# Optimization experiments

Hardware: AMD Instinct MI355X
Metric: run time of the kernel (lower is better)

The kernel has to match this reference:

```python
import jax, jax.numpy as jnp
from jax import lax

D_MODEL = 1024
BATCH = 8
SEQ = 4096
DEPTH = 4

GRID_W = 64
CTX_LEN = 256
HEAD_DIM = 64
A_HEADS = 6
A_W = A_HEADS * HEAD_DIM
W_LORA = 64
A_LORA = 64
G_LORA = 128
A_COLS = 3 * A_W + W_LORA + A_LORA + G_LORA
B_GROUPS = 4
B_W = B_GROUPS * HEAD_DIM
CHUNK = 128
B_COLS = 2 * B_W
C_HEADS = 6
C_KV_HEADS = 2
C_GROUP = C_HEADS // C_KV_HEADS
C_W = C_HEADS * HEAD_DIM
C_KV_W = C_KV_HEADS * HEAD_DIM
C_COLS = C_W + 2 * C_KV_W
Q_BLOCK = 128
ROPE_THETA = 10000.0
ROPE_PAIRS = HEAD_DIM // 4
MIX_W = A_W + B_W + C_W
IN_COLS = A_COLS + B_COLS + C_COLS
D_FF = -(-8 * D_MODEL // (3 * 256)) * 256
NORM_EPS = 1e-6
GN_EPS = 64e-5


def rmsnorm(x, g):
    xf = x.astype(jnp.float32)
    y = xf * lax.rsqrt(jnp.mean(xf * xf, axis=-1, keepdims=True) + NORM_EPS)
    return (y * g.astype(jnp.float32)).astype(x.dtype)


def modulate(h, shift, scale):
    return h * (1 + scale) + shift


def swiglu(h, w1, w2):
    gate, up = jnp.split(h @ w1, 2, axis=-1)
    return (jax.nn.silu(gate) * up) @ w2


def short_conv3(z, w):
    zp = jnp.pad(z, ((0, 0), (1, 1), (0, 0)))
    return zp[:, :-2] * w[0] + zp[:, 1:-1] * w[1] + zp[:, 2:] * w[2]


def rope1d(x, ang):
    half = x.shape[-1] // 2
    cos = jnp.cos(ang).astype(x.dtype)
    sin = jnp.sin(ang).astype(x.dtype)
    x1, x2 = x[..., :half], x[..., half:]
    return jnp.concatenate([x1 * cos - x2 * sin, x2 * cos + x1 * sin], axis=-1)


def rope2d(x, ang_row, ang_col):
    half = HEAD_DIM // 2
    return jnp.concatenate([rope1d(x[..., :half], ang_row[None, :, None, :]),
                            rope1d(x[..., half:], ang_col[None, :, None, :])], axis=-1)


def heads(t):
    return t.reshape(t.shape[:-1] + (t.shape[-1] // HEAD_DIM, HEAD_DIM))


def rwkv_prepare(zA, conv, w0, w_up, a0, a_up, g_up, k_k, k_a):
    zA = short_conv3(zA, conv)
    r, k, v, wd, ad, gd = jnp.split(
        zA, [A_W, 2 * A_W, 3 * A_W, 3 * A_W + W_LORA, 3 * A_W + W_LORA + A_LORA], axis=-1)
    w_pre = (w0[:, None, None, :] + jnp.einsum('btr,drc->dbtc', jnp.tanh(wd), w_up)).astype(jnp.float32)
    decay = jnp.exp(-jnp.exp(-jax.nn.softplus(-w_pre) - 0.5))
    a = jax.nn.sigmoid(a0[:, None, None, :] + jnp.einsum('btr,drc->dbtc', ad, a_up))
    g = jax.nn.sigmoid(gd) @ g_up
    kk = heads(k * k_k).astype(jnp.float32)
    kk = kk / jnp.maximum(jnp.sqrt(jnp.sum(kk * kk, axis=-1, keepdims=True)), 1e-12)
    k_dir = k[None] * (1 + (a - 1) * k_a)
    return heads(r), heads(decay), heads(k_dir), heads(v), kk, heads(a), g


def _two_dirs(fwd, bwd):
    return jnp.moveaxis(jnp.stack([fwd, jnp.flip(bwd, axis=1)]).astype(jnp.float32), 2, 0)


def rwkv_scan(r, decay, k_dir, v, kk, a, state0):
    def step(S, inp):
        r_t, w_t, k_t, v_t, kk_t, a_t = inp
        sa = jnp.einsum('dbhij,dbhj->dbhi', S, -kk_t)
        S = S * w_t[..., None, :] + sa[..., :, None] * (kk_t * a_t)[..., None, :] + v_t[..., :, None] * k_t[..., None, :]
        return S, jnp.einsum('dbhij,dbhj->dbhi', S, r_t)
    xs = (_two_dirs(r, r), _two_dirs(decay[0], decay[1]), _two_dirs(k_dir[0], k_dir[1]),
          _two_dirs(v, v), _two_dirs(kk, kk), _two_dirs(a[0], a[1]))
    S, y = lax.scan(step, state0, xs)
    y = jnp.moveaxis(y, 0, 2)
    return y[0] + jnp.flip(y[1], axis=1), S


def rwkv_output(y_sum, r, k_dir, v, g, r_k, ln_g, ln_b, dtype):
    mu = jnp.mean(y_sum, axis=-1, keepdims=True)
    var = jnp.mean(jnp.square(y_sum - mu), axis=-1, keepdims=True)
    yn = ((y_sum - mu) * lax.rsqrt(var + GN_EPS)).reshape(y_sum.shape[:2] + (A_W,))
    yn = yn * ln_g.astype(jnp.float32) + ln_b.astype(jnp.float32)
    bonus = jnp.sum((r[None] * k_dir * r_k).astype(jnp.float32), axis=(0, -1))[..., None] * v.astype(jnp.float32)
    out = (yn + bonus.reshape(yn.shape)) * g.astype(jnp.float32)
    return out.astype(dtype)


def spatial_gate(zB, norm_g, sg_w, sg_b):
    zB = jax.nn.gelu(zB)
    u, v = jnp.split(zB, 2, axis=-1)
    n_b, t = v.shape[:2]
    v = rmsnorm(v.reshape(n_b, t, B_GROUPS, HEAD_DIM), norm_g.reshape(B_GROUPS, HEAD_DIM))
    v = v.reshape(n_b, t // CHUNK, CHUNK, B_GROUPS, HEAD_DIM)
    mixed = jnp.einsum('gpq,bnqgc->bnpgc', sg_w, v) + sg_b.T[:, :, None]
    return u * mixed.reshape(n_b, t, B_W)


def _split_qkv(zC):
    q, k, v = jnp.split(zC, [C_W, C_W + C_KV_W], axis=-1)
    return heads(q), heads(k), heads(v)


def _attend(q, keys, vals):
    s = jnp.einsum('bqhgd,bkhd->bhgqk', q, keys).astype(jnp.float32) * (HEAD_DIM ** -0.5)
    p = jax.nn.softmax(s, axis=-1).astype(vals.dtype)
    return jnp.einsum('bhgqk,bkhd->bqhgd', p, vals)


def gqa_attention(zC, zCc, q_g, k_g, ang_row, ang_col, need_ctx_out):
    q, k, v = _split_qkv(zC)
    qc, kc, vc = _split_qkv(zCc)
    q = rope2d(rmsnorm(q, q_g), ang_row, ang_col)
    k = rope2d(rmsnorm(k, k_g), ang_row, ang_col)
    kc = rmsnorm(kc, k_g)
    k_all = jnp.concatenate([k, kc], axis=1)
    v_all = jnp.concatenate([v, vc], axis=1)
    n_b, t = q.shape[:2]
    qb = q.reshape(n_b, t // Q_BLOCK, Q_BLOCK, C_KV_HEADS, C_GROUP, HEAD_DIM).swapaxes(0, 1)
    o = lax.map(lambda qblk: _attend(qblk, k_all, v_all), qb)
    o = o.swapaxes(0, 1).reshape(n_b, t, C_W)
    oc = None
    if need_ctx_out:
        qc = rmsnorm(qc, q_g).reshape(qc.shape[:2] + (C_KV_HEADS, C_GROUP, HEAD_DIM))
        oc = _attend(qc, kc, vc).reshape(qc.shape[:2] + (C_W,))
    return o, oc


def hybrid_layer(x, xc, c_act, cc_act, ang_row, ang_col, need_ctx_out,
                 n1, n2, ada_w, ada_b, w_in, conv, w0, w_up, a0, a_up, g_up, k_k, k_a, r_k,
                 ln_g, ln_b, sg_norm, sg_w, sg_b, q_g, k_g, w_out, w1, w2):
    sh1, sc1, g1, sh2, sc2, g2 = jnp.split((c_act @ ada_w + ada_b)[:, None, :], 6, axis=-1)
    shc1, scc1, gc1, shc2, scc2, gc2 = jnp.split(cc_act @ ada_w + ada_b, 6, axis=-1)
    z = modulate(rmsnorm(x, n1), sh1, sc1) @ w_in
    zc = modulate(rmsnorm(xc, n1), shc1, scc1) @ w_in
    zA, zB, zC = jnp.split(z, [A_COLS, A_COLS + B_COLS], axis=-1)
    zAc, zBc, zCc = jnp.split(zc, [A_COLS, A_COLS + B_COLS], axis=-1)

    pa = (conv, w0, w_up, a0, a_up, g_up, k_k, k_a)
    rc, dc, kdc, vcc, kkc, ac, gcA = rwkv_prepare(zAc, *pa)
    state0 = jnp.zeros((2, x.shape[0], A_HEADS, HEAD_DIM, HEAD_DIM), jnp.float32)
    yc, state_ctx = rwkv_scan(rc, dc, kdc, vcc, kkc, ac, state0)
    r, d, kd, v, kk, a, gA = rwkv_prepare(zA, *pa)
    y, _ = rwkv_scan(r, d, kd, v, kk, a, state_ctx)
    oA = rwkv_output(y, r, kd, v, gA, r_k, ln_g, ln_b, x.dtype)
    oB = spatial_gate(zB, sg_norm, sg_w, sg_b)
    oC, oCc = gqa_attention(zC, zCc, q_g, k_g, ang_row, ang_col, need_ctx_out)

    x = x + g1 * (jnp.concatenate([oA, oB, oC], axis=-1) @ w_out)
    x = x + g2 * swiglu(modulate(rmsnorm(x, n2), sh2, sc2), w1, w2)
    if need_ctx_out:
        oAc = rwkv_output(yc, rc, kdc, vcc, gcA, r_k, ln_g, ln_b, xc.dtype)
        oBc = spatial_gate(zBc, sg_norm, sg_w, sg_b)
        xc = xc + gc1 * (jnp.concatenate([oAc, oBc, oCc], axis=-1) @ w_out)
        xc = xc + gc2 * swiglu(modulate(rmsnorm(xc, n2), shc2, scc2), w1, w2)
    return x, xc


def setup_inputs(seed: int = 0) -> dict:
    key = jax.random.key(seed)
    ks = jax.random.split(key, 32)
    f32 = jnp.float32

    def nrm(k, shape, scale):
        return jax.random.normal(k, shape, f32) * scale

    conv_base = jnp.array([0.25, 0.8, 0.25], f32)[None, :, None]
    return {
        "x": nrm(ks[0], (BATCH, SEQ, D_MODEL), 1.0),
        "c": nrm(ks[1], (BATCH, D_MODEL), 1.0),
        "ctx": nrm(ks[2], (BATCH, CTX_LEN, D_MODEL), 1.0),
        "c_ctx": nrm(ks[3], (D_MODEL,), 1.0),
        "norm1_g": 1.0 + nrm(ks[4], (DEPTH, D_MODEL), 0.05),
        "norm2_g": 1.0 + nrm(ks[5], (DEPTH, D_MODEL), 0.05),
        "ada_w": nrm(ks[6], (DEPTH, D_MODEL, 6 * D_MODEL), 0.5 * D_MODEL ** -0.5),
        "ada_b": nrm(ks[7], (DEPTH, 6 * D_MODEL), 0.02),
        "w_in": nrm(ks[8], (DEPTH, D_MODEL, IN_COLS), D_MODEL ** -0.5),
        "rwkv_conv": conv_base + nrm(ks[9], (DEPTH, 3, A_COLS), 0.05),
        "rwkv_w0": jax.random.uniform(ks[10], (DEPTH, 2, A_W), f32, -5.0, 0.5),
        "rwkv_w_up": nrm(ks[11], (DEPTH, 2, W_LORA, A_W), 0.5 * W_LORA ** -0.5),
        "rwkv_a0": nrm(ks[12], (DEPTH, 2, A_W), 0.5),
        "rwkv_a_up": nrm(ks[13], (DEPTH, 2, A_LORA, A_W), 0.5 * A_LORA ** -0.5),
        "rwkv_g_up": nrm(ks[14], (DEPTH, G_LORA, A_W), G_LORA ** -0.5),
        "rwkv_k_k": 0.85 + nrm(ks[15], (DEPTH, A_W), 0.05),
        "rwkv_k_a": 1.0 + nrm(ks[16], (DEPTH, A_W), 0.05),
        "rwkv_r_k": nrm(ks[17], (DEPTH, A_HEADS, HEAD_DIM), 0.1),
        "rwkv_ln_g": 1.0 + nrm(ks[18], (DEPTH, A_W), 0.05),
        "rwkv_ln_b": nrm(ks[19], (DEPTH, A_W), 0.02),
        "sg_norm_g": 1.0 + nrm(ks[20], (DEPTH, B_W), 0.05),
        "sg_w": nrm(ks[21], (DEPTH, B_GROUPS, CHUNK, CHUNK), CHUNK ** -0.5),
        "sg_b": 1.0 + nrm(ks[22], (DEPTH, B_GROUPS, CHUNK), 0.05),
        "q_norm_g": 1.0 + nrm(ks[23], (DEPTH, HEAD_DIM), 0.05),
        "k_norm_g": 1.0 + nrm(ks[24], (DEPTH, HEAD_DIM), 0.05),
        "w_out": nrm(ks[25], (DEPTH, MIX_W, D_MODEL), MIX_W ** -0.5),
        "ffn_w1": nrm(ks[26], (DEPTH, D_MODEL, 2 * D_FF), D_MODEL ** -0.5),
        "ffn_w2": nrm(ks[27], (DEPTH, D_FF, D_MODEL), D_FF ** -0.5),
        "final_norm_g": 1.0 + nrm(ks[28], (D_MODEL,), 0.05),
    }


def reference(x, c, ctx, c_ctx, norm1_g, norm2_g, ada_w, ada_b, w_in, rwkv_conv, rwkv_w0, rwkv_w_up,
              rwkv_a0, rwkv_a_up, rwkv_g_up, rwkv_k_k, rwkv_k_a, rwkv_r_k, rwkv_ln_g, rwkv_ln_b,
              sg_norm_g, sg_w, sg_b, q_norm_g, k_norm_g, w_out, ffn_w1, ffn_w2, final_norm_g):
    n_tok = x.shape[1]
    ROWS = n_tok // GRID_W
    row = jnp.repeat(jnp.arange(ROWS, dtype=jnp.float32), GRID_W)
    col = jnp.tile(jnp.arange(GRID_W, dtype=jnp.float32), ROWS)
    inv_freq = ROPE_THETA ** (-jnp.arange(ROPE_PAIRS, dtype=jnp.float32) / ROPE_PAIRS)
    ang_row = row[:, None] * inv_freq[None, :]
    ang_col = col[:, None] * inv_freq[None, :]
    c_act = jax.nn.silu(c)
    cc_act = jax.nn.silu(c_ctx)
# ... rest of the reference not shown
```

## Files before the change

### kernel.hip

```cpp
#include <hip/hip_runtime.h>
#include <hip/hip_bf16.h>
#include <hip/hip_cooperative_groups.h>
#include <cstdio>
namespace cg = cooperative_groups;

typedef __attribute__((ext_vector_type(8))) short bf16x8;
typedef __attribute__((ext_vector_type(4))) float f32x4;
typedef unsigned short u16;
typedef __attribute__((ext_vector_type(2))) float float2v;

#define DEV __device__ __forceinline__
DEV int tid_l() { int t = threadIdx.x; asm volatile("" : "+v"(t)); return t; }
DEV int bid_l() { int b = blockIdx.x; asm volatile("" : "+s"(b)); return b; }

constexpr int DM = 1024, NBATCH = 8, SEQ = 4096, DEPTH = 4, CTXL = 256;
constexpr int MC = NBATCH * CTXL;
constexpr int ML = NBATCH * SEQ;
constexpr int MT = MC + ML;
constexpr int INC = 2560, DFF = 2816;
constexpr int NMT = MT / 128;
#ifndef PROBE_MASK
#define PROBE_MASK 0
#endif
#define SCAN_REP 1
// ... 635 lines not shown
          *(float4*)(dst + c) = o;
          ssq += o.x * o.x + o.y * o.y + o.z * o.z + o.w * o.w;
          if (gx.aout) {
            *(uint2*)(gx.aout + (size_t)r * DM + c) =
                make_uint2(pk2(o.x * gm[ni].x, o.y * gm[ni].y), pk2(o.z * gm[ni].z, o.w * gm[ni].w));
          }
        }
        ssq += __shfl_xor(ssq, 16);
        ssq += __shfl_xor(ssq, 32);
        if (quad == 0) {
          const float old_ = unsafeAtomicAdd(gx.rss_acc + r, ssq);
          asm volatile("" ::"v"(old_));
        }
        __builtin_amdgcn_sched_barrier(0);
      }
    } else {
      const int hc0 = (en0 >> 1) + wc * 32;
#pragma unroll
      for (int mi = 0; mi < 4; ++mi) {
        const int r = em0 + wr * 64 + mi * 16 + l15;
#pragma unroll
        for (int pp = 0; pp < 2; ++pp) {
          float hv[4];
#pragma unroll
          for (int j = 0; j < 4; ++j) hv[j] = siluf_(acc[mi][2 * pp][j]) * acc[mi][2 * pp + 1][j];
          *(uint2*)(p.h + (size_t)r * DFF + hc0 + pp * 16 + quad * 4) = make_uint2(pk2(hv[0], hv[1]), pk2(hv[2], hv[3]));
        }
        __builtin_amdgcn_sched_barrier(0);
      }
    }
  }
}
#undef G_GL
#undef G_LS
#undef G_COMPUTE
#undef G_MAP

template <int LPR>
DEV float red_lpr(float v) {
  v += dppf<0xB1>(v);
  v += dppf<0x4E>(v);
  if (LPR >= 8) v += dppf<0x141>(v);
  if (LPR >= 16) v += dppf<0x140>(v);
  return v;
}

constexpr int SCAN_LPR = 8;
constexpr int SCAN_RPB = 256 / SCAN_LPR;
constexpr int SCAN_NPART = 64 / SCAN_RPB;
constexpr int SCAN_JL = 64 / SCAN_LPR;
constexpr int SCAN_ITEMS = 96 * SCAN_NPART;

DEV float red8_sum(float v) {
  v += dppf<0xB1>(v);
  v += dppf<0x4E>(v);
  v += dppf<0x141>(v);
  return v;
}
DEV float tanh_fast(float x) {
  float e = __expf(2.f * x);
  return 1.f - 2.f * __builtin_amdgcn_rcpf(1.f + e);
}

struct ChunkPos { int len, rowbase, tlo; };
DEV ChunkPos chunk_pos(int c, int d, int b) {
  ChunkPos cp;
  const int s0 = c * 16;
  int pos0;
  if (s0 < 256) { cp.len = 256; pos0 = s0; cp.rowbase = b * 256; }
  else { cp.len = 4096; pos0 = s0 - 256; cp.rowbase = MC + b * 4096; }
  cp.tlo = d ? (cp.len - 16 - pos0) : pos0;
  return cp;
}

constexpr int SC_R = 0, SC_KD = 12288, SC_V = 24576, SC_W = 30720, SC_KA = 38912, SC_NKK = 47104;

DEV void cvt8(const uint4 u, float4& lo, float4& hi) {
  lo.x = __uint_as_float(u.x << 16); lo.y = __uint_as_float(u.x & 0xffff0000u);
  lo.z = __uint_as_float(u.y << 16); lo.w = __uint_as_float(u.y & 0xffff0000u);
  hi.x = __uint_as_float(u.z << 16); hi.y = __uint_as_float(u.z & 0xffff0000u);
  hi.z = __uint_as_float(u.w << 16); hi.w = __uint_as_float(u.w & 0xffff0000u);
}

DEV void scan_item(const P& p, int l, int item, char* smem) {
  const int tid = tid_l(), lane = tid & 63, wid = tid >> 6, l15 = lane & 15, quad = lane >> 4;
  constexpr int LPR = SCAN_LPR, RPB = SCAN_RPB, JL = SCAN_JL, NV = RPB / 8;
  const int scan = item / SCAN_NPART, part = item % SCAN_NPART;
  const int d = scan / 48, b = (scan % 48) / 6, h = scan % 6;
  const int rloc = tid / LPR, jq = tid % LPR;
  const int irow = part * RPB + rloc;
  const int j0 = jq * JL;

  const int c_ts = (tid & 127) >> 3, c_ch = tid & 7;
  const int c_col = (tid < 128 ? 0 : 384) + h * 64 + c_ch * 8;
  const int v_ts = tid / NV, v_ch = tid % NV;
  const int v_col = 768 + h * 64 + part * RPB + v_ch * 8;

  const int n2 = wid * 16 + l15;
  bf16x8 bW[2], bA[2];
  {
    const u16* wb = p.wUpT + ((size_t)(l * 2 + d) * 384 + h * 64 + n2) * 64 + quad * 8;
    const u16* ab = p.aUpT + ((size_t)(l * 2 + d) * 384 + h * 64 + n2) * 64 + quad * 8;
    bW[0] = *(const bf16x8*)(wb);
    bW[1] = *(const bf16x8*)(wb + 32);
    bA[0] = *(const bf16x8*)(ab);
    bA[1] = *(const bf16x8*)(ab + 32);
  }
  const float w0v = p.w0[(size_t)(l * 2 + d) * 384 + h * 64 + n2];
  const float a0v = p.a0[(size_t)(l * 2 + d) * 384 + h * 64 + n2];
  const float kkc = p.k_k[l * 384 + h * 64 + n2], kac = p.k_a[l * 384 + h * 64 + n2], rkc = p.r_k[l * 384 + h * 64 + n2];

  float2v S2[JL / 2];
#pragma unroll
  for (int j = 0; j < JL / 2; ++j) S2[j] = float2v{0.f, 0.f};
  uint4 g_rk, g_v;
  bf16x8 g_wd0, g_wd1, g_ad0, g_ad1;
  float g_inv[4];

#define SC_GLOAD1(CC)                                                                                  \
  {                                                                                                    \
    const ChunkPos cp_ = chunk_pos((CC), d, b);                                                        \
    g_rk = *(const uint4*)(p.z + (size_t)(cp_.rowbase + cp_.tlo + c_ts) * INC + c_col);                \
    if (tid < 16 * NV) g_v = *(const uint4*)(p.z + (size_t)(cp_.rowbase + cp_.tlo + v_ts) * INC + v_col);  \
  }
#define SC_GLOAD2(CC)                                                                                  \
  {                                                                                                    \
    const ChunkPos cp_ = chunk_pos((CC), d, b);                                                        \
    const u16* rp_ = p.z + (size_t)(cp_.rowbase + cp_.tlo + l15) * INC + 1152 + quad * 8;              \
    g_wd0 = *(const bf16x8*)(rp_);                                                                     \
    g_wd1 = *(const bf16x8*)(rp_ + 32);                                                                \
    g_ad0 = *(const bf16x8*)(rp_ + 64);                                                                \
    g_ad1 = *(const bf16x8*)(rp_ + 96);                                                                \
    _Pragma("unroll") for (int j = 0; j < 4; ++j)                                                      \
      g_inv[j] = p.invn[(size_t)(cp_.rowbase + cp_.tlo + quad * 4 + j) * 8 + h];                       \
  }
#define SC_STAGE1(CC)                                                                                  \
  {                                                                                                    \
    const int i3_ = (CC) % 3;                                                                          \
    float4 lo_, hi_;                                                                                   \
    cvt8(g_rk, lo_, hi_);                                                                              \
    float* dst_ = (float*)(smem + (tid < 128 ? SC_R : SC_KD) + i3_ * 4096) + c_ts * 64 + c_ch * 8;     \
    *(float4*)dst_ = lo_;                                                                              \
    *(float4*)(dst_ + 4) = hi_;                                                                        \
    if (tid < 16 * NV) {                                                                               \
      cvt8(g_v, lo_, hi_);                                                                             \
      float* dv_ = (float*)(smem + SC_V + i3_ * 2048) + v_ts * RPB + v_ch * 8;                         \
      *(float4*)dv_ = lo_;                                                                             \
      *(float4*)(dv_ + 4) = hi_;                                                                       \
    }                                                                                                  \
  }
#define SC_STAGE2(CC)                                                                                  \
  {                                                                                                    \
    const int i3_ = (CC) % 3, i2_ = (CC)&1;                                                            \
    const ChunkPos cp_ = chunk_pos((CC), d, b);                                                        \
    f32x4 accW = f32x4{0.f, 0.f, 0.f, 0.f}, accA = f32x4{0.f, 0.f, 0.f, 0.f};                          \
    accW = mfma16(g_wd0, bW[0], accW);                                                                 \
    accW = mfma16(g_wd1, bW[1], accW);                                                                 \
    accA = mfma16(g_ad0, bA[0], accA);                                                                 \
    accA = mfma16(g_ad1, bA[1], accA);                                                                 \
    float bon_[4];                                                                                     \
    _Pragma("unroll") for (int j = 0; j < 4; ++j) {                                                    \
      const int ts = quad * 4 + j;                                                                     \
      float* kdp = (float*)(smem + SC_KD + i3_ * 4096) + ts * 64 + n2;                                 \
      const float kv = *kdp;                                                                           \
      const float rv = *((const float*)(smem + SC_R + i3_ * 4096) + ts * 64 + n2);                     \
      const float sg = sigmoidf_(w0v + accW[j]);                                                       \
      const float wv = __expf(-0.6065306597126334f * sg);                                              \
      const float av = sigmoidf_(a0v + accA[j]);                                                       \
      const float kn = kv * kkc * g_inv[j];                                                            \
      const float kd = kv * (1.f + (av - 1.f) * kac);                                                  \
      *((float*)(smem + SC_W + i2_ * 4096) + ts * 64 + n2) = wv;                                       \
      *((float*)(smem + SC_NKK + i2_ * 4096) + ts * 64 + n2) = -kn;                                    \
      *((float*)(smem + SC_KA + i2_ * 4096) + ts * 64 + n2) = kn * av;                                 \
      *kdp = kd;                                                                                       \
      bon_[j] = rv * kd * rkc;                                                                         \
    }                                                                                                  \
    _Pragma("unroll") for (int j = 0; j < 4; ++j) bon_[j] = red16_sum(bon_[j]);                        \
    if (l15 == 0 && part == 0) {                                                                       \
      _Pragma("unroll") for (int j = 0; j < 4; ++j)                                                    \
        p.bonus[(size_t)(cp_.rowbase + cp_.tlo + quad * 4 + j) * 48 + (d * 6 + h) * 4 + wid] = bon_[j]; \
    }                                                                                                  \
  }

  __builtin_amdgcn_s_setprio(3);
  SC_GLOAD1(0);
  SC_GLOAD2(0);
  SC_STAGE1(0);
  SC_GLOAD1(1);
  __syncthreads();
  SC_STAGE2(0);
  SC_STAGE1(1);
  SC_GLOAD1(2);
  SC_GLOAD2(1);
  __syncthreads();

  for (int c = 0; c < 272; ++c) {
    {
      const int i3 = c % 3, i2 = c & 1;
      const ChunkPos cp = chunk_pos(c, d, b);
      const float* pW = (const float*)(smem + SC_W + i2 * 4096) + j0;
      const float* pN = (const float*)(smem + SC_NKK + i2 * 4096) + j0;
      const float* pA = (const float*)(smem + SC_KA + i2 * 4096) + j0;
      const float* pD = (const float*)(smem + SC_KD + i3 * 4096) + j0;
      const float* pR = (const float*)(smem + SC_R + i3 * 4096) + j0;
      const float* pV = (const float*)(smem + SC_V + i3 * 2048) + rloc;
      float* yp = p.y + ((size_t)d * MT + cp.rowbase + cp.tlo) * 384 + h * 64 + irow;
      float yk0 = 0.f, yk1 = 0.f;
      constexpr int NQ = JL / 4;
      float4 cw[NQ], cn[NQ], ca[NQ], cd[NQ], cr[NQ];
      float cvi;
#define SC_LD(TS, W, N, A, D, R, VI)                                                             \
      _Pragma("unroll") for (int q = 0; q < NQ; ++q) {                                           \
        W[q] = *(const float4*)(pW + (TS)*64 + q * 4); N[q] = *(const float4*)(pN + (TS)*64 + q * 4); \
        A[q] = *(const float4*)(pA + (TS)*64 + q * 4); D[q] = *(const float4*)(pD + (TS)*64 + q * 4); \
        R[q] = *(const float4*)(pR + (TS)*64 + q * 4);                                           \
      }                                                                                          \
      VI = pV[(TS)*RPB];
      {
        const int ts0 = d ? 15 : 0;
        SC_LD(ts0, cw, cn, ca, cd, cr, cvi)
      }
#pragma unroll
      for (int si = 0; si < 16; ++si) {
        float4 xw[NQ], xn[NQ], xa[NQ], xd[NQ], xr[NQ];
        float xvi = 0.f;
        if (si + 1 < 16) {
          const int tsn = d ? 14 - si : si + 1;
          SC_LD(tsn, xw, xn, xa, xd, xr, xvi)
        }
        float2v sa2 = S2[0] * float2v{cn[0].x, cn[0].y};
        sa2 = S2[1] * float2v{cn[0].z, cn[0].w} + sa2;
        if constexpr (NQ == 2) {
          float2v sb2 = S2[2] * float2v{cn[1].x, cn[1].y};
          sb2 = S2[3] * float2v{cn[1].z, cn[1].w} + sb2;
          sa2 = sa2 + sb2;
        }
        const float2v viv = float2v{cvi, cvi};
        float2v u2[JL / 2];
#pragma unroll
        for (int q = 0; q < NQ; ++q) {
          u2[2 * q] = S2[2 * q] * float2v{cw[q].x, cw[q].y} + viv * float2v{cd[q].x, cd[q].y};
          u2[2 * q + 1] = S2[2 * q + 1] * float2v{cw[q].z, cw[q].w} + viv * float2v{cd[q].z, cd[q].w};
        }
        const float sa = LPR == 16 ? red16_sum(sa2.x + sa2.y) : red8_sum(sa2.x + sa2.y);
        const float2v sav = float2v{sa, sa};
#pragma unroll
        for (int q = 0; q < NQ; ++q) {
          S2[2 * q] = sav * float2v{ca[q].x, ca[q].y} + u2[2 * q];
          S2[2 * q + 1] = sav * float2v{ca[q].z, ca[q].w} + u2[2 * q + 1];
        }
        float2v y2 = S2[0] * float2v{cr[0].x, cr[0].y};
        y2 = S2[1] * float2v{cr[0].z, cr[0].w} + y2;
        if constexpr (NQ == 2) {
          float2v yb2 = S2[2] * float2v{cr[1].x, cr[1].y};
          yb2 = S2[3] * float2v{cr[1].z, cr[1].w} + yb2;
          y2 = y2 + yb2;
        }
        const float yv = LPR == 16 ? red16_sum(y2.x + y2.y) : red8_sum(y2.x + y2.y);
        if (si < LPR) yk0 = (jq == si) ? yv : yk0;
        else yk1 = (jq == si - LPR) ? yv : yk1;
        if (si + 1 < 16) {
#pragma unroll
          for (int q = 0; q < NQ; ++q) { cw[q] = xw[q]; cn[q] = xn[q]; ca[q] = xa[q]; cd[q] = xd[q]; cr[q] = xr[q]; }
          cvi = xvi;
        }
      }
#undef SC_LD
      {
        const int tsa = d ? 15 - jq : jq;
        yp[(size_t)tsa * 384] = yk0;
        if constexpr (LPR == 8) {
          const int tsb = d ? 7 - jq : 8 + jq;
          yp[(size_t)tsb * 384] = yk1;
        }
      }
    }
    if (c + 1 < 272) SC_STAGE2(c + 1);
    if (c + 2 < 272) SC_STAGE1(c + 2);
    if (c + 3 < 272) SC_GLOAD1(c + 3);
    if (c + 2 < 272) SC_GLOAD2(c + 2);
    __syncthreads();
  }
  __builtin_amdgcn_s_setprio(0);
#undef SC_GLOAD1
#undef SC_GLOAD2
#undef SC_STAGE1
#undef SC_STAGE2
}

DEV void attn_item(const P& p, int item, char* smem) {
  const int tid = tid_l(), lane = tid & 63, wid = tid >> 6, l15 = lane & 15, quad = lane >> 4;
  bool lat = item < 1536;
  int b, hq, qb;
  if (lat) { b = item / 192; int rem = item % 192; hq = rem / 32; qb = rem % 32; }
  else { int i2 = item - 1536; b = i2 / 12; int rem = i2 % 12; hq = rem / 2; qb = rem % 2; }
  const int kvh = hq / 3;
  const int qrow0 = lat ? MC + b * 4096 + qb * 128 : b * 256 + qb * 128;
  const int nkt = lat ? 68 : 4;
  const float LOG2E = 1.4426950408889634f;

  bf16x8 qf[2][2];
#pragma unroll
  for (int mi = 0; mi < 2; ++mi)
#pragma unroll
    for (int ks = 0; ks < 2; ++ks)
      qf[mi][ks] = *(const bf16x8*)(p.z + (size_t)(qrow0 + wid * 32 + mi * 16 + l15) * INC + 1920 + hq * 64 + ks * 32 + quad * 8);

  f32x4 Ot[2][4];
  float mrow[2], lpart[2];
#pragma unroll
  for (int mi = 0; mi < 2; ++mi) {
#pragma unroll
    for (int nd = 0; nd < 4; ++nd) Ot[mi][nd] = f32x4{0.f, 0.f, 0.f, 0.f};
    mrow[mi] = -1e30f;
    lpart[mi] = 0.f;
  }
  const int lrow = tid >> 3, lch = tid & 7;
  uint4 rk0, rk1, rv0, rv1;
#define ATT_GLOAD(KT)                                                                         \
  {                                                                                           \
    const int kt_ = (KT);                                                                     \
    const u16* kp;                                                                            \
    const u16* vp;                                                                            \
    int vstride;                                                                              \
    if (lat && kt_ < 64) {                                                                    \
      kp = p.z + (size_t)(MC + b * 4096 + kt_ * 64) * INC + 2304 + kvh * 64;                  \
      vp = p.vTl + (size_t)((b * 2 + kvh) * 64) * SEQ + kt_ * 64;                             \
      vstride = SEQ;                                                                          \
    } else {                                                                                  \
      const int kc = lat ? kt_ - 64 : kt_;                                                    \
      kp = p.z + (size_t)(b * 256 + kc * 64) * INC + 2304 + kvh * 64;                         \
      vp = p.vTc + (size_t)((b * 2 + kvh) * 64) * CTXL + kc * 64;                             \
      vstride = CTXL;                                                                         \
// ... 86 lines not shown
#pragma unroll
      for (int mi = 0; mi < 2; ++mi)
#pragma unroll
        for (int nd = 0; nd < 4; ++nd) Ot[mi][nd] = mfma16(vf[nd], pf[mi][s2], Ot[mi][nd]);
    }
    if (kt + 1 < nkt) ATT_LSTORE(buf ^ 1);
    __syncthreads();
  }
#undef ATT_GLOAD
#undef ATT_LSTORE
#pragma unroll
  for (int mi = 0; mi < 2; ++mi) {
    float lsum = lpart[mi];
    lsum += __shfl_xor(lsum, 16);
    lsum += __shfl_xor(lsum, 32);
    const float inv = 1.f / lsum;
    const int r = qrow0 + wid * 32 + mi * 16 + l15;
#pragma unroll
    for (int nd = 0; nd < 4; ++nd)
      *(uint2*)(p.act + (size_t)r * DM + 640 + hq * 64 + nd * 16 + quad * 4) =
          make_uint2(pk2(Ot[mi][nd][0] * inv, Ot[mi][nd][1] * inv), pk2(Ot[mi][nd][2] * inv, Ot[mi][nd][3] * inv));
  }
}

DEV void sgate_item(const P& p, int l, int ck, int g, char* smem) {
  const int tid = tid_l(), lane = tid & 63, wid = tid >> 6, l15 = lane & 15, quad = lane >> 4;
  const int m0 = ck * 128;
  u16* sVT = (u16*)smem;
  {
    const int q = tid >> 1, half = tid & 1;
    const u16* src = p.z + (size_t)(m0 + q) * INC + 1408 + 256 + g * 64 + half * 32;
    float v[32];
    float ss = 0.f;
#pragma unroll
    for (int cidx = 0; cidx < 4; ++cidx) {
      uint4 u = *(const uint4*)(src + cidx * 8);
      unsigned uu[4] = {u.x, u.y, u.z, u.w};
#pragma unroll
      for (int e = 0; e < 4; ++e) {
        float f0 = geluf_(bf2f((u16)(uu[e] & 0xffff)));
        float f1 = geluf_(bf2f((u16)(uu[e] >> 16)));
        v[cidx * 8 + e * 2] = f0;
        v[cidx * 8 + e * 2 + 1] = f1;
        ss += f0 * f0 + f1 * f1;
      }
    }
    ss += __shfl_xor(ss, 1);
    const float rstd = rsqrtf(ss * (1.f / 64.f) + 1e-6f);
    const float* gn = p.sgn + l * 256 + g * 64 + half * 32;
#pragma unroll
    for (int e = 0; e < 32; ++e) sVT[(half * 32 + e) * 136 + q] = f2bf(v[e] * rstd * gn[e]);
  }
  __syncthreads();
  f32x4 acc[2][4];
#pragma unroll
  for (int mi = 0; mi < 2; ++mi)
#pragma unroll
    for (int ni = 0; ni < 4; ++ni) acc[mi][ni] = f32x4{0.f, 0.f, 0.f, 0.f};
  const u16* Wg = p.sgW + (size_t)(l * 4 + g) * 128 * 128;
#pragma unroll
  for (int ks = 0; ks < 4; ++ks) {
    bf16x8 a[2], bb[4];
#pragma unroll
    for (int mi = 0; mi < 2; ++mi) a[mi] = *(const bf16x8*)(Wg + (size_t)(wid * 32 + mi * 16 + l15) * 128 + ks * 32 + quad * 8);
#pragma unroll
    for (int ni = 0; ni < 4; ++ni) bb[ni] = *(const bf16x8*)(sVT + (ni * 16 + l15) * 136 + ks * 32 + quad * 8);
#pragma unroll
    for (int mi = 0; mi < 2; ++mi)
#pragma unroll
      for (int ni = 0; ni < 4; ++ni) acc[mi][ni] = mfma16(a[mi], bb[ni], acc[mi][ni]);
  }
#pragma unroll
  for (int mi = 0; mi < 2; ++mi)
#pragma unroll
    for (int j = 0; j < 4; ++j) {
      const int pr = wid * 32 + mi * 16 + quad * 4 + j;
      const float bias = p.sg_b[(size_t)(l * 4 + g) * 128 + pr];
#pragma unroll
      for (int ni = 0; ni < 4; ++ni) {
        const int c = ni * 16 + l15;
        float u = geluf_(bf2f(p.z[(size_t)(m0 + pr) * INC + 1408 + g * 64 + c]));
        p.act[(size_t)(m0 + pr) * DM + 384 + g * 64 + c] = f2bf(u * (acc[mi][ni][j] + bias));
      }
    }
  __syncthreads();
}

DEV void mix_phase(const P& p, int l, char* smem, int cidx) {
  __shared__ int s_item;
  const bool last = (l == DEPTH - 1);
  const int n_attn = last ? 1536 : 1632;
  const int ck_lo = last ? 16 : 0;
  const int n_sg = (NMT - ck_lo) * 4;
  const int total = SCAN_ITEMS + n_attn + n_sg;
  const int bid = bid_l();
  bool first = bid < SCAN_ITEMS;
  for (;;) {
    int it;
    if (first) {
      it = bid;
      first = false;
    } else {
      if (tid_l() == 0) s_item = SCAN_ITEMS + atomicAdd(p.cnt + cidx, 1);
      __syncthreads();
      it = s_item;
      __syncthreads();
    }
    if (it >= total) break;
    if (it < SCAN_ITEMS) {
      int nr = SCAN_REP; asm volatile("" : "+s"(nr));
      for (int rr = 0; rr < nr; ++rr) scan_item(p, l, it, smem);
    } else if (it < SCAN_ITEMS + n_attn) {
      int nr = ATT_REP; asm volatile("" : "+s"(nr));
      for (int rr = 0; rr < nr; ++rr) { attn_item(p, it - SCAN_ITEMS, smem); __syncthreads(); }
    } else {
      int i2 = it - SCAN_ITEMS - n_attn;
      int nr = SG_REP; asm volatile("" : "+s"(nr));
      for (int rr = 0; rr < nr; ++rr) sgate_item(p, l, ck_lo + (i2 >> 2), i2 & 3, smem);
    }
  }
}

DEV void apost_phase(const P& p, int l, int mt_lo, char* smem) {
  const int tid = tid_l(), lane = tid & 63, wid = tid >> 6, l15 = lane & 15, quad = lane >> 4;
  for (int i = bid_l() * 256 + tid; i < MT; i += gridDim.x * 256) { p.rss1[i] = 0.f; p.rss2[i] = 0.f; }
  const int nit = (NMT - mt_lo) * 6;
  for (int it = bid_l(); it < nit; it += gridDim.x) {
    const int mt = mt_lo + it / 6;
    const int hh = it % 6;
    const int m0 = mt * 128;
    bf16x8 a[2][4];
#pragma unroll
    for (int mi = 0; mi < 2; ++mi)
#pragma unroll
      for (int ks = 0; ks < 4; ++ks)
        a[mi][ks] = *(const bf16x8*)(p.z + (size_t)(m0 + wid * 32 + mi * 16 + l15) * INC + 1280 + ks * 32 + quad * 8);
    {
      f32x4 acc[2][4];
#pragma unroll
      for (int mi = 0; mi < 2; ++mi)
#pragma unroll
        for (int ni = 0; ni < 4; ++ni) acc[mi][ni] = f32x4{0.f, 0.f, 0.f, 0.f};
#pragma unroll
      for (int ks = 0; ks < 4; ++ks) {
        bf16x8 bb[4];
#pragma unroll
        for (int ni = 0; ni < 4; ++ni)
          bb[ni] = *(const bf16x8*)(p.gUpT + ((size_t)l * 384 + hh * 64 + ni * 16 + l15) * 128 + ks * 32 + quad * 8);
#pragma unroll
        for (int mi = 0; mi < 2; ++mi)
#pragma unroll
          for (int ni = 0; ni < 4; ++ni) acc[mi][ni] = mfma16(bb[ni], a[mi][ks], acc[mi][ni]);
      }
      float4 lg[4], lb[4];
#pragma unroll
      for (int ni = 0; ni < 4; ++ni) {
        lg[ni] = *(const float4*)(p.ln_g + l * 384 + hh * 64 + ni * 16 + quad * 4);
        lb[ni] = *(const float4*)(p.ln_b + l * 384 + hh * 64 + ni * 16 + quad * 4);
      }
#pragma unroll
      for (int mi = 0; mi < 2; ++mi) {
        const int r = m0 + wid * 32 + mi * 16 + l15;
        float4 ys[4];
        uint2 vraw[4];
        float sm = 0.f;
#pragma unroll
        for (int ni = 0; ni < 4; ++ni) {
          const int c = hh * 64 + ni * 16 + quad * 4;
          const float4 y0 = *(const float4*)(p.y + (size_t)r * 384 + c);
          const float4 y1 = *(const float4*)(p.y + ((size_t)MT + r) * 384 + c);
          ys[ni] = make_float4(y0.x + y1.x, y0.y + y1.y, y0.z + y1.z, y0.w + y1.w);
          vraw[ni] = *(const uint2*)(p.z + (size_t)r * INC + 768 + c);
          sm += (ys[ni].x + ys[ni].y) + (ys[ni].z + ys[ni].w);
        }
        const float4 bq0 = *(const float4*)(p.bonus + (size_t)r * 48 + hh * 4);
        const float4 bq1 = *(const float4*)(p.bonus + (size_t)r * 48 + (6 + hh) * 4);
        const float bon = (bq0.x + bq0.y) + (bq0.z + bq0.w) + (bq1.x + bq1.y) + (bq1.z + bq1.w);
        sm += __shfl_xor(sm, 16);
        sm += __shfl_xor(sm, 32);
        const float mean = sm * (1.f / 64.f);
        float vs = 0.f;
#pragma unroll
        for (int ni = 0; ni < 4; ++ni) {
          ys[ni].x -= mean; ys[ni].y -= mean; ys[ni].z -= mean; ys[ni].w -= mean;
          vs += ys[ni].x * ys[ni].x + ys[ni].y * ys[ni].y + ys[ni].z * ys[ni].z + ys[ni].w * ys[ni].w;
        }
        vs += __shfl_xor(vs, 16);
        vs += __shfl_xor(vs, 32);
        const float rstd = rsqrtf(vs * (1.f / 64.f) + 64e-5f);
#pragma unroll
        for (int ni = 0; ni < 4; ++ni) {
          const int c = hh * 64 + ni * 16 + quad * 4;
          const float v0 = __uint_as_float(vraw[ni].x << 16), v1 = __uint_as_float(vraw[ni].x & 0xffff0000u);
          const float v2 = __uint_as_float(vraw[ni].y << 16), v3 = __uint_as_float(vraw[ni].y & 0xffff0000u);
          const float o0 = (ys[ni].x * rstd * lg[ni].x + lb[ni].x + bon * v0) * acc[mi][ni][0];
          const float o1 = (ys[ni].y * rstd * lg[ni].y + lb[ni].y + bon * v1) * acc[mi][ni][1];
          const float o2 = (ys[ni].z * rstd * lg[ni].z + lb[ni].z + bon * v2) * acc[mi][ni][2];
          const float o3 = (ys[ni].w * rstd * lg[ni].w + lb[ni].w + bon * v3) * acc[mi][ni][3];
          *(uint2*)(p.act + (size_t)r * DM + c) = make_uint2(pk2(o0, o1), pk2(o2, o3));
        }
        __builtin_amdgcn_sched_barrier(0);
      }
    }
  }
}

DEV uint2 ld8(const u16* q) { return *(const uint2*)q; }
DEV void up4(const uint2 u, float (&f)[4]) {
  f[0] = __uint_as_float(u.x << 16); f[1] = __uint_as_float(u.x & 0xffff0000u);
  f[2] = __uint_as_float(u.y << 16); f[3] = __uint_as_float(u.y & 0xffff0000u);
}
DEV void prep_phase(const P& p, int l, XcdBarrier& xb) {
  const int tid = tid_l(), lane = tid & 63, l15 = lane & 15;
  const int nb = gridDim.x, bid = bid_l();
  constexpr int NR = 8;
  const int rpb = (((MT + nb - 1) / nb) + NR - 1) & ~(NR - 1);
  const int ra = bid * rpb;
  const int rb = min(ra + rpb, MT);
  const bool active = ra < MT;
  const bool has1 = tid < 96;
  const int col0 = tid * 4, col1 = 1024 + tid * 4;
  uint2 hp0 = make_uint2(0, 0), hn0 = hp0, hp1 = hp0, hn1 = hp0;
  if (active) {
    if (ra > 0) { hp0 = ld8(p.z + (size_t)(ra - 1) * INC + col0); if (has1) hp1 = ld8(p.z + (size_t)(ra - 1) * INC + col1); }
    if (rb < MT) { hn0 = ld8(p.z + (size_t)rb * INC + col0); if (has1) hn1 = ld8(p.z + (size_t)rb * INC + col1); }
  }
  xcd_barrier(xb);
  if (!active) return;
  const float* cw = p.conv + (size_t)l * 3 * 1408;
#pragma unroll 1
  for (int pass = 0; pass < 2; ++pass) {
    if (pass == 1 && !has1) break;
    const int col = pass ? col1 : col0;
    const int typ = col < 1152 ? 0 : (col < 1216 ? 1 : (col < 1280 ? 0 : 2));
    const bool isk = col >= 384 && col < 768;
    float c0[4], c1[4], c2[4], kk4[4];
#pragma unroll
    for (int e = 0; e < 4; ++e) {
      c0[e] = cw[col + e]; c1[e] = cw[1408 + col + e]; c2[e] = cw[2816 + col + e];
      kk4[e] = isk ? p.k_k[l * 384 + (col - 384) + e] : 0.f;
    }
    const int hh = isk ? (col - 384) >> 6 : 0;
    u16* zc = p.z + col;
    uint2 prev = pass ? hp1 : hp0;
    const uint2 halo_n = pass ? hn1 : hn0;
    uint2 cur = ld8(zc + (size_t)ra * INC);
    for (int r = ra; r < rb; r += NR) {
      uint2 w[NR + 2];
      w[0] = prev;
      w[1] = cur;
#pragma unroll
      for (int q = 0; q < NR; ++q) {
        const int rr = r + 1 + q;
        w[q + 2] = rr < rb ? ld8(zc + (size_t)rr * INC) : halo_n;
      }
#pragma unroll
      for (int q = 0; q < NR; ++q) {
        const int rr = r + q;
        const uint2 xp = w[q], xc = w[q + 1], xn = w[q + 2];
        const int tt = rr < MC ? (rr & 255) : ((rr - MC) & 4095);
        const int len = rr < MC ? 256 : 4096;
        const float mp = tt > 0 ? 1.f : 0.f, mn = tt < len - 1 ? 1.f : 0.f;
        float fp[4], fc[4], fn[4], o[4];
        up4(xp, fp); up4(xc, fc); up4(xn, fn);
#pragma unroll
        for (int e = 0; e < 4; ++e) {
          float v = fc[e] * c1[e] + mp * (fp[e] * c0[e]) + mn * (fn[e] * c2[e]);
          if (typ == 1) v = tanh_fast(v);
          else if (typ == 2) v = sigmoidf_(v);
          o[e] = v;
        }
        if (isk) {
          float q0 = o[0] * kk4[0], q1 = o[1] * kk4[1], q2 = o[2] * kk4[2], q3 = o[3] * kk4[3];
          float ss = red16_sum(q0 * q0 + q1 * q1 + q2 * q2 + q3 * q3);
          if (l15 == 0 && rr < rb) p.invn[(size_t)rr * 8 + hh] = 1.f / fmaxf(sqrtf(ss), 1e-12f);
        }
        if (rr < rb) *(uint2*)(zc + (size_t)rr * INC) = make_uint2(pk2(o[0], o[1]), pk2(o[2], o[3]));
      }
      prev = w[NR];
      cur = w[NR + 1];
    }
  }
}

__global__ void __launch_bounds__(256, 2) fwd_megakernel(P p, int ph_lo, int ph_hi) {
  __shared__ __attribute__((aligned(16))) char smem[65536 - 16];
  cg::grid_group grid = cg::this_grid();
  XcdBarrier xb = xcd_barrier_post(p.xbar);
  if (ph_hi < 0) grid.sync();
  for (int ph = ph_lo; ph < ph_hi; ++ph) {
    if (ph > ph_lo) xcd_barrier(xb);
    if (ph == 0) { phase0(p, smem); continue; }
    if (ph == 1) { phase0b(p, smem); continue; }
    if (ph == 2 + 6 * DEPTH) { final_norm(p); continue; }
    const int l = (ph - 2) / 6, sub = (ph - 2) % 6;
    const bool last = (l == DEPTH - 1);
    const int mt_lo = last ? 16 : 0;
    GX g0{};
    g0.rss_acc = nullptr; g0.aout = nullptr; g0.gnext = nullptr; g0.lmod = 0; g0.scoff = 0;
    if (sub == 0) {
      gemm_phase<EPI_Z>(p, l, p.act, DM, p.wIn + (size_t)l * 2560 * 1024, 1024, 20, 0, 0, smem, g0, 0);
    } else if (sub == 1) {
      prep_phase(p, l, xb);
      xcd_barrier(xb);
      mix_phase(p, l, smem, l);
    } else if (sub == 2) {
      apost_phase(p, l, mt_lo, smem);
    } else if (sub == 3 || sub == 5) {
      const bool g4 = sub == 5;
      GX gx{};
      gx.rss_acc = g4 ? p.rss1 : p.rss2;
      gx.aout = g4 ? (last ? nullptr : p.act) : p.act2;
      gx.gnext = g4 ? p.n1g + (last ? 0 : (l + 1) * DM) : p.n2g + l * DM;
      gx.lmod = g4 ? (last ? l : l + 1) : l;
      gx.scoff = g4 ? 1024 : 4096;
      gemm_phase<EPI_RES>(p, l, g4 ? p.h : p.act, g4 ? DFF : DM,
                          g4 ? p.w2t + (size_t)l * 1024 * 2816 : p.wOut + (size_t)l * 1024 * 1024, g4 ? 2816 : 1024, 8, mt_lo,
                          g4 ? 5120 : 2048, smem, gx, 0);
    } else {
      gemm_phase<EPI_SWIGLU>(p, l, p.act2, DM, p.w1t + (size_t)l * 5632 * 1024, 1024, 44, mt_lo, 0, smem, g0, 0);
    }
  }
}

extern "C" void kernel_launch(void* const* d_in, const int* in_sizes, int n_in, void* d_out, int out_size, void* d_ws,
                              size_t ws_size, hipStream_t stream) {
  static int grid_blocks = 0;
  if (!grid_blocks) {
    int dev = 0, cus = 0, per_cu = 0;
    hipGetDevice(&dev);
// ... 50 lines not shown
```

Measured before the change: 10.68 ms.

## Recompute RWKV bonus term in output epilogue instead of scan kernel

Removes the per-chunk bonus computation (r·k̃·r_k reduction) and its global stores from the RWKV scan stage. The bonus is instead recomputed in the post-scan group-norm/gating epilogue, with an extra small MFMA pass over the a-LoRA up-projection for both directions and fresh loads of r and k from z. This shortens the latency-critical sequential scan and drops the bonus buffer round trip, but adds redundant MFMA and sigmoid work plus extra z reads in the epilogue.

```diff
diff --git a/kernel.hip b/kernel.hip
--- a/kernel.hip
+++ b/kernel.hip
@@ -811,18 +811,15 @@
 #define SC_STAGE2(CC)                                                                                  \
   {                                                                                                    \
     const int i3_ = (CC) % 3, i2_ = (CC)&1;                                                            \
-    const ChunkPos cp_ = chunk_pos((CC), d, b);                                                        \
     f32x4 accW = f32x4{0.f, 0.f, 0.f, 0.f}, accA = f32x4{0.f, 0.f, 0.f, 0.f};                          \
     accW = mfma16(g_wd0, bW[0], accW);                                                                 \
     accW = mfma16(g_wd1, bW[1], accW);                                                                 \
     accA = mfma16(g_ad0, bA[0], accA);                                                                 \
     accA = mfma16(g_ad1, bA[1], accA);                                                                 \
-    float bon_[4];                                                                                     \
     _Pragma("unroll") for (int j = 0; j < 4; ++j) {                                                    \
       const int ts = quad * 4 + j;                                                                     \
       float* kdp = (float*)(smem + SC_KD + i3_ * 4096) + ts * 64 + n2;                                 \
       const float kv = *kdp;                                                                           \
-      const float rv = *((const float*)(smem + SC_R + i3_ * 4096) + ts * 64 + n2);                     \
       const float sg = sigmoidf_(w0v + accW[j]);                                                       \
       const float wv = __expf(-0.6065306597126334f * sg);                                              \
       const float av = sigmoidf_(a0v + accA[j]);                                                       \
@@ -832,12 +829,6 @@
       *((float*)(smem + SC_NKK + i2_ * 4096) + ts * 64 + n2) = -kn;                                    \
       *((float*)(smem + SC_KA + i2_ * 4096) + ts * 64 + n2) = kn * av;                                 \
       *kdp = kd;                                                                                       \
-      bon_[j] = rv * kd * rkc;                                                                         \
-    }                                                                                                  \
-    _Pragma("unroll") for (int j = 0; j < 4; ++j) bon_[j] = red16_sum(bon_[j]);                        \
-    if (l15 == 0 && part == 0) {                                                                       \
-      _Pragma("unroll") for (int j = 0; j < 4; ++j)                                                    \
-        p.bonus[(size_t)(cp_.rowbase + cp_.tlo + quad * 4 + j) * 48 + (d * 6 + h) * 4 + wid] = bon_[j]; \
     }                                                                                                  \
   }
 
@@ -1230,6 +1221,70 @@
 #pragma unroll
           for (int ni = 0; ni < 4; ++ni) acc[mi][ni] = mfma16(bb[ni], a[mi][ks], acc[mi][ni]);
       }
+      float bonv[2] = {0.f, 0.f};
+      {
+        float bon0 = 0.f, bon1 = 0.f;
+        uint2 kraw[2][4], rraw[2][4];
+#pragma unroll
+        for (int mi = 0; mi < 2; ++mi)
+#pragma unroll
+          for (int ni = 0; ni < 4; ++ni) {
+            const size_t ro = (size_t)(m0 + wid * 32 + mi * 16 + l15) * INC + hh * 64 + ni * 16 + quad * 4;
+            rraw[mi][ni] = *(const uint2*)(p.z + ro);
+            kraw[mi][ni] = *(const uint2*)(p.z + ro + 384);
+          }
+#pragma unroll
+        for (int dd = 0; dd < 2; ++dd) {
+          f32x4 aacc[2][4];
+#pragma unroll
+          for (int mi = 0; mi < 2; ++mi)
+#pragma unroll
+            for (int ni = 0; ni < 4; ++ni) aacc[mi][ni] = f32x4{0.f, 0.f, 0.f, 0.f};
+#pragma unroll
+          for (int ks = 0; ks < 2; ++ks) {
+            bf16x8 af[2], bb2[4];
+#pragma unroll
+            for (int mi = 0; mi < 2; ++mi)
+              af[mi] = *(const bf16x8*)(p.z + (size_t)(m0 + wid * 32 + mi * 16 + l15) * INC + 1216 + ks * 32 + quad * 8);
+#pragma unroll
+            for (int ni = 0; ni < 4; ++ni)
+              bb2[ni] = *(const bf16x8*)(p.aUpT + ((size_t)(l * 2 + dd) * 384 + hh * 64 + ni * 16 + l15) * 64 + ks * 32 + quad * 8);
+#pragma unroll
+            for (int mi = 0; mi < 2; ++mi)
+#pragma unroll
+              for (int ni = 0; ni < 4; ++ni) aacc[mi][ni] = mfma16(bb2[ni], af[mi], aacc[mi][ni]);
+          }
+#pragma unroll
+          for (int ni = 0; ni < 4; ++ni) {
+            const int c = hh * 64 + ni * 16 + quad * 4;
+            const float4 a04 = *(const float4*)(p.a0 + (size_t)(l * 2 + dd) * 384 + c);
+            const float4 ka4 = *(const float4*)(p.k_a + l * 384 + c);
+            const float4 rk4 = *(const float4*)(p.r_k + l * 384 + c);
+#define BON_TERM(K_, R_, A0_, KA_, RK_, ACC_)                                              \
+            {                                                                                 \
+              const float av_ = sigmoidf_((A0_) + (ACC_));                                    \
+              bsum += (R_) * ((K_) * (1.f + (av_ - 1.f) * (KA_))) * (RK_);                    \
+            }
+#pragma unroll
+            for (int mi = 0; mi < 2; ++mi) {
+              const uint2 kr = kraw[mi][ni], rr2 = rraw[mi][ni];
+              float bsum = 0.f;
+              BON_TERM(__uint_as_float(kr.x << 16), __uint_as_float(rr2.x << 16), a04.x, ka4.x, rk4.x, aacc[mi][ni][0])
+              BON_TERM(__uint_as_float(kr.x & 0xffff0000u), __uint_as_float(rr2.x & 0xffff0000u), a04.y, ka4.y, rk4.y, aacc[mi][ni][1])
+              BON_TERM(__uint_as_float(kr.y << 16), __uint_as_float(rr2.y << 16), a04.z, ka4.z, rk4.z, aacc[mi][ni][2])
+              BON_TERM(__uint_as_float(kr.y & 0xffff0000u), __uint_as_float(rr2.y & 0xffff0000u), a04.w, ka4.w, rk4.w, aacc[mi][ni][3])
+              if (mi == 0) bon0 += bsum; else bon1 += bsum;
+            }
+#undef BON_TERM
+          }
+        }
+        bonv[0] = bon0; bonv[1] = bon1;
+#pragma unroll
+        for (int mi = 0; mi < 2; ++mi) {
+          bonv[mi] += __shfl_xor(bonv[mi], 16);
+          bonv[mi] += __shfl_xor(bonv[mi], 32);
+        }
+      }
       float4 lg[4], lb[4];
 #pragma unroll
       for (int ni = 0; ni < 4; ++ni) {
@@ -1251,9 +1306,7 @@
           vraw[ni] = *(const uint2*)(p.z + (size_t)r * INC + 768 + c);
           sm += (ys[ni].x + ys[ni].y) + (ys[ni].z + ys[ni].w);
         }
-        const float4 bq0 = *(const float4*)(p.bonus + (size_t)r * 48 + hh * 4);
-        const float4 bq1 = *(const float4*)(p.bonus + (size_t)r * 48 + (6 + hh) * 4);
-        const float bon = (bq0.x + bq0.y) + (bq0.z + bq0.w) + (bq1.x + bq1.y) + (bq1.z + bq1.w);
+        const float bon = bonv[mi];
         sm += __shfl_xor(sm, 16);
         sm += __shfl_xor(sm, 32);
         const float mean = sm * (1.f / 64.f);
```

Result: no change. 10.63 ms (-0.4%).
